# Performance work log

Hardware: AMD Instinct MI355X
Metric: run time of the kernel (lower is better)

## Reference

```python
import jax, jax.numpy as jnp
from jax import lax
import numpy as np

D_MODEL = 1024
BATCH = 8
SEQ = 4096
DEPTH = 1

MEM_LEN = 256
D_MIX = D_MODEL
DSA_HEADS = 8
DSA_HEAD_DIM = 64
IDX_HEADS = 8
IDX_DIM = 32
TOPK_MAX = 256
Q_BLOCK = 128
GLA_HEADS = 4
GLA_DK = 64
GLA_DV = 128
GLA_GATE_RANK = 16
GLA_GATE_TEMP = 16.0
GLA_CHUNK = 64
ROPE_THETA = 500000.0
ROPE_FRACTION = 4
XATTN_HEADS = 4
XATTN_HEAD_DIM = D_MODEL // XATTN_HEADS
PEER_N_KEYS = 128
PEER_N_EXPERTS = PEER_N_KEYS * PEER_N_KEYS
PEER_HEADS = 8
PEER_D_KEY = 256
PEER_TOPK = 16
PEER_BLOCK = 128
LN_EPS = 1e-5
RMS_EPS = 1e-6
DEEPNORM_ALPHA = (2.0 * DEPTH) ** 0.25
DEEPNORM_BETA = (8.0 * DEPTH) ** -0.25
IN_SPLITS = (
    DSA_HEADS * DSA_HEAD_DIM,
    DSA_HEADS * DSA_HEAD_DIM,
    DSA_HEADS * DSA_HEAD_DIM,
    IDX_HEADS * IDX_DIM,
    IDX_DIM,
    IDX_HEADS,
    GLA_HEADS * GLA_DK,
    GLA_HEADS * GLA_DK,
    GLA_HEADS * GLA_DV,
    GLA_GATE_RANK,
    GLA_HEADS * GLA_DV,
)
IN_IS_VALUE = (False, False, True, False, False, False, False, False, True, False, False)
IN_WIDTH = sum(IN_SPLITS)


def layer_norm(x, g, b):
    xf = x.astype(jnp.float32)
    mu = jnp.mean(xf, axis=-1, keepdims=True)
    var = jnp.mean(jnp.square(xf - mu), axis=-1, keepdims=True)
    return ((xf - mu) * lax.rsqrt(var + LN_EPS) * g.astype(jnp.float32) + b.astype(jnp.float32)).astype(x.dtype)


def rms_norm(x, g):
    xf = x.astype(jnp.float32)
    return xf * lax.rsqrt(jnp.mean(jnp.square(xf), axis=-1, keepdims=True) + RMS_EPS) * g.astype(jnp.float32)


def rotary_partial(x, positions):
    d = x.shape[-1]
    r = d // ROPE_FRACTION
    half = r // 2
    inv_freq = ROPE_THETA ** (-jnp.arange(half, dtype=jnp.float32) / half)
    ang = positions.astype(jnp.float32)[..., None] * inv_freq
    cos = jnp.cos(ang)[:, :, None, :]
    sin = jnp.sin(ang)[:, :, None, :]
    xf = x.astype(jnp.float32)
    x1, x2, x_pass = xf[..., :half], xf[..., half:r], xf[..., r:]
    out = jnp.concatenate([x1 * cos - x2 * sin, x2 * cos + x1 * sin, x_pass], axis=-1)
    return out.astype(x.dtype)


def dsa_attention(q, k, v, q_idx, k_idx, w_idx):
    B, S = q.shape[0], q.shape[1]
    n_sel = min(TOPK_MAX, S // 4)
    nb = S // Q_BLOCK

    def to_blocks(a):
        return jnp.moveaxis(a.reshape((B, nb, Q_BLOCK) + a.shape[2:]), 1, 0)

    k_idx_f = k_idx.astype(jnp.float32)
    key_pos = jnp.arange(S)
    b_ix = jnp.arange(B)[:, None, None]
    idx_scale = IDX_DIM ** -0.5
    w_scale = IDX_HEADS ** -0.5
    attn_scale = DSA_HEAD_DIM ** -0.5

    def block(args):
        blk, qb, qib, wb = args
        q_pos = blk * Q_BLOCK + jnp.arange(Q_BLOCK)
        causal = key_pos[None, :] <= q_pos[:, None]
        dots = jnp.einsum('bqhd,bsd->bqhs', qib.astype(jnp.float32), k_idx_f) * idx_scale
        score = jnp.einsum('bqh,bqhs->bqs', wb.astype(jnp.float32) * w_scale, jax.nn.relu(dots))
        score = jnp.where(causal[None], score, -jnp.inf)
        _, sel = lax.top_k(score, n_sel)
        valid = sel <= q_pos[None, :, None]
        k_sel = k[b_ix, sel]
        v_sel = v[b_ix, sel]
        logits = jnp.einsum('bqhd,bqkhd->bqhk', qb.astype(jnp.float32), k_sel.astype(jnp.float32)) * attn_scale
        logits = jnp.where(valid[:, :, None, :], logits, -jnp.inf)
        p = jax.nn.softmax(logits, axis=-1)
        return jnp.einsum('bqhk,bqkhd->bqhd', p.astype(v.dtype), v_sel)

    outs = lax.map(block, (jnp.arange(nb), to_blocks(q), to_blocks(q_idx), to_blocks(w_idx)))
    return jnp.moveaxis(outs, 0, 1).reshape(B, S, DSA_HEADS * DSA_HEAD_DIM)


def gla_chunked(q, k, v, log_a):
    B, S, H, dk = q.shape
    dv = v.shape[-1]
    C = GLA_CHUNK
    N = S // C

    def chunks(a):
        return a.astype(jnp.float32).reshape(B, N, C, H, a.shape[-1]).transpose(0, 3, 1, 2, 4)

    qc = chunks(q) * dk ** -0.5
    kc, vc, ac = chunks(k), chunks(v), chunks(log_a)
    bcum = jnp.cumsum(ac, axis=3)
    b_last = bcum[:, :, :, -1:, :]
    q_dec = qc * jnp.exp(bcum)
    k_inv = kc * jnp.exp(-bcum)
    k_to_end = kc * jnp.exp(b_last - bcum)
    causal = jnp.tril(jnp.ones((C, C), dtype=bool))
    attn = jnp.where(causal, jnp.einsum('bhncd,bhnsd->bhncs', q_dec, k_inv), 0.0)
    o_intra = jnp.einsum('bhncs,bhnse->bhnce', attn, vc)
    chunk_kv = jnp.einsum('bhnsd,bhnse->bhnde', k_to_end, vc)
    chunk_decay = jnp.exp(b_last[:, :, :, 0, :])

    def step(state, inp):
        decay, kv = inp
        return decay[..., None] * state + kv, state

    init = jnp.zeros((B, H, dk, dv), jnp.float32)
    _, prev = lax.scan(step, init, (jnp.moveaxis(chunk_decay, 2, 0), jnp.moveaxis(chunk_kv, 2, 0)))
    prev = jnp.moveaxis(prev, 0, 2)
    o_inter = jnp.einsum('bhncd,bhnde->bhnce', q_dec, prev)
    return (o_intra + o_inter).transpose(0, 2, 3, 1, 4).reshape(B, S, H, dv)


def hybrid_mixer(x, positions, w_in, gate_up, gate_bias, norm_g, w_out):
    B, S, _ = x.shape
    proj = jnp.einsum('bsd,de->bse', x, w_in)
    splits = np.cumsum(IN_SPLITS)[:-1].tolist()
    (q, k, v, q_idx, k_idx, w_idx, g_q, g_k, g_v, g_lr, g_r) = jnp.split(proj, splits, axis=-1)

    def heads(a, n):
        return a.reshape(B, S, n, a.shape[-1] // n)

    q = rotary_partial(heads(q, DSA_HEADS), positions)
    k = rotary_partial(heads(k, DSA_HEADS), positions)
    q_idx = rotary_partial(heads(q_idx, IDX_HEADS), positions)
    k_idx = rotary_partial(k_idx[:, :, None, :], positions)[:, :, 0, :]
    y_dsa = dsa_attention(q, k, heads(v, DSA_HEADS), q_idx, k_idx, w_idx)

    log_a = jax.nn.log_sigmoid((g_lr @ gate_up + gate_bias).astype(jnp.float32)) / GLA_GATE_TEMP
    o = gla_chunked(heads(g_q, GLA_HEADS), heads(g_k, GLA_HEADS), heads(g_v, GLA_HEADS),
                    log_a.reshape(B, S, GLA_HEADS, GLA_DK))
    o = rms_norm(o, norm_g).reshape(B, S, GLA_HEADS * GLA_DV).astype(x.dtype)
    y_gla = o * jax.nn.silu(g_r)

    y = jnp.concatenate([y_dsa, y_gla], axis=-1)
    return y @ w_out


def memory_cross_attention(x, mem, w_q, w_k, w_v, w_o):
    B, S, _ = x.shape
    M = mem.shape[1]
    q = (x @ w_q).reshape(B, S, XATTN_HEADS, XATTN_HEAD_DIM)
    k = (mem @ w_k).reshape(B, M, XATTN_HEADS, XATTN_HEAD_DIM)
    v = (mem @ w_v).reshape(B, M, XATTN_HEADS, XATTN_HEAD_DIM)
    logits = jnp.einsum('bshd,bmhd->bhsm', q.astype(jnp.float32), k.astype(jnp.float32)) * XATTN_HEAD_DIM ** -0.5
    p = jax.nn.softmax(logits, axis=-1).astype(v.dtype)
    o = jnp.einsum('bhsm,bmhd->bshd', p, v).reshape(B, S, D_MODEL)
    return o @ w_o


def peer(x, w_query, sub_keys_1, sub_keys_2, expert_down, expert_up):
    B, S, D = x.shape
    half = PEER_D_KEY // 2
    q = (x @ w_query).reshape(B, S, PEER_HEADS, PEER_D_KEY).astype(jnp.float32)
    s1 = jnp.einsum('bshd,nd->bshn', q[..., :half], sub_keys_1.astype(jnp.float32))
    s2 = jnp.einsum('bshd,nd->bshn', q[..., half:], sub_keys_2.astype(jnp.float32))
    v1, i1 = lax.top_k(s1, PEER_TOPK)
    v2, i2 = lax.top_k(s2, PEER_TOPK)
    n_cand = PEER_TOPK * PEER_TOPK
    cand = (v1[..., :, None] + v2[..., None, :]).reshape(B, S, PEER_HEADS, n_cand)
    cand_idx = (i1[..., :, None] * PEER_N_KEYS + i2[..., None, :]).reshape(B, S, PEER_HEADS, n_cand)
    top_s, pos = lax.top_k(cand, PEER_TOPK)
    experts = jnp.take_along_axis(cand_idx, pos, axis=-1)
    gates = jax.nn.softmax(top_s, axis=-1)

    T = B * S
    nb = T // PEER_BLOCK
    hk = PEER_HEADS * PEER_TOPK
    xb = x.reshape(nb, PEER_BLOCK, D)
    eb = experts.reshape(nb, PEER_BLOCK, hk)
    gb = gates.reshape(nb, PEER_BLOCK, hk)

    def block(args):
        xt, et, gt = args
        u = expert_down[et]
        act = jax.nn.gelu(jnp.einsum('td,tkd->tk', xt, u).astype(jnp.float32), approximate=False)
        vv = expert_up[et]
        return jnp.einsum('tk,tkd->td', (gt * act).astype(xt.dtype), vv)

    y = lax.map(block, (xb, eb, gb))
    return y.reshape(B, S, D)


def setup_inputs(seed: int = 0) -> dict:
    key = jax.random.key(seed)
    ks = jax.random.split(key, 24)
    f32 = jnp.float32
    nrm = lambda k, shape, scale: jax.random.normal(k, shape, f32) * scale
    col_scale = jnp.concatenate([jnp.full((n,), DEEPNORM_BETA if is_v else 1.0, f32)
                                 for n, is_v in zip(IN_SPLITS, IN_IS_VALUE)])
    return {
        "x": nrm(ks[0], (BATCH, SEQ, D_MODEL), 1.0),
        "positions": jnp.broadcast_to(jnp.arange(SEQ, dtype=jnp.int32)[None, :], (BATCH, SEQ)),
        "mem": nrm(ks[1], (BATCH, MEM_LEN, D_MODEL), 1.0),
        "w_in": nrm(ks[2], (DEPTH, D_MODEL, IN_WIDTH), D_MODEL ** -0.5) * col_scale,
        "gla_gate_up": nrm(ks[3], (DEPTH, GLA_GATE_RANK, GLA_HEADS * GLA_DK), GLA_GATE_RANK ** -0.5),
        "gla_gate_bias": nrm(ks[4], (DEPTH, GLA_HEADS * GLA_DK), 0.1),
        "gla_norm_g": 1.0 + nrm(ks[5], (DEPTH, GLA_DV), 0.01),
        "w_out": nrm(ks[6], (DEPTH, D_MIX, D_MODEL), D_MIX ** -0.5) * DEEPNORM_BETA,
        "ln_mix_g": 1.0 + nrm(ks[7], (DEPTH, D_MODEL), 0.01),
        "ln_mix_b": nrm(ks[8], (DEPTH, D_MODEL), 0.01),
        "xattn_w_q": nrm(ks[9], (DEPTH, D_MODEL, D_MODEL), D_MODEL ** -0.5),
        "xattn_w_k": nrm(ks[10], (DEPTH, D_MODEL, D_MODEL), D_MODEL ** -0.5),
        "xattn_w_v": nrm(ks[11], (DEPTH, D_MODEL, D_MODEL), D_MODEL ** -0.5) * DEEPNORM_BETA,
        "xattn_w_o": nrm(ks[12], (DEPTH, D_MODEL, D_MODEL), D_MODEL ** -0.5) * DEEPNORM_BETA,
        "ln_mem_g": 1.0 + nrm(ks[13], (DEPTH, D_MODEL), 0.01),
        "ln_mem_b": nrm(ks[14], (DEPTH, D_MODEL), 0.01),
        "peer_w_query": nrm(ks[15], (DEPTH, D_MODEL, PEER_HEADS * PEER_D_KEY), D_MODEL ** -0.5),
        "peer_sub_keys_1": nrm(ks[16], (DEPTH, PEER_N_KEYS, PEER_D_KEY // 2), (PEER_D_KEY // 2) ** -0.5),
        "peer_sub_keys_2": nrm(ks[17], (DEPTH, PEER_N_KEYS, PEER_D_KEY // 2), (PEER_D_KEY // 2) ** -0.5),
        "peer_expert_down": nrm(ks[18], (DEPTH, PEER_N_EXPERTS, D_MODEL), D_MODEL ** -0.5),
        "peer_expert_up": nrm(ks[19], (DEPTH, PEER_N_EXPERTS, D_MODEL), PEER_HEADS ** -0.5) * DEEPNORM_BETA,
        "ln_ffn_g": 1.0 + nrm(ks[20], (DEPTH, D_MODEL), 0.01),
        "ln_ffn_b": nrm(ks[21], (DEPTH, D_MODEL), 0.01),
    }


def reference(x, positions, mem, w_in, gla_gate_up, gla_gate_bias, gla_norm_g, w_out,
              ln_mix_g, ln_mix_b, xattn_w_q, xattn_w_k, xattn_w_v, xattn_w_o, ln_mem_g, ln_mem_b,
              peer_w_query, peer_sub_keys_1, peer_sub_keys_2, peer_expert_down, peer_expert_up,
              ln_ffn_g, ln_ffn_b):
# ... rest of the reference not shown
```

## Files before the change

### kernel.hip

```cpp
#include <hip/hip_runtime.h>
#include <hip/hip_cooperative_groups.h>
#include <cstdio>
#include <cmath>
namespace cg = cooperative_groups;

#define DI __device__ __forceinline__
typedef short bf16x8 __attribute__((ext_vector_type(8)));
typedef short bf16x4 __attribute__((ext_vector_type(4)));
typedef float f32x16 __attribute__((ext_vector_type(16)));
typedef float f32x4 __attribute__((ext_vector_type(4)));
typedef unsigned u32x4 __attribute__((ext_vector_type(4)));
typedef unsigned u32x2 __attribute__((ext_vector_type(2)));
typedef unsigned short u16;
typedef __bf16 bf2_t __attribute__((ext_vector_type(2)));
typedef float f2_t __attribute__((ext_vector_type(2)));

#define MFMA(a, b, c) __builtin_amdgcn_mfma_f32_32x32x16_bf16((a), (b), (c), 0, 0, 0)

constexpr int T_ = 32768;
constexpr int S_ = 4096;
constexpr int TMW = 2368;
constexpr int TM_Q = 0, TM_K = 512, TM_QI = 1024, TM_KI = 1280, TM_WI = 1312, TM_GLR = 1320, TM_GQ = 1344, TM_GK = 1600, TM_GR = 1856;
constexpr int PROJ_N = 3456;
constexpr float ALPHA = 1.189207115002721f;
// ... 149 lines not shown
      u32x4 o;
#pragma unroll
      for (int c = 0; c < 4; ++c) {
        int t = __builtin_amdgcn_cvt_pk_fp8_f32(v[c][0] * sc, v[c][1] * sc, 0, false);
        t = __builtin_amdgcn_cvt_pk_fp8_f32(v[c][2] * sc, v[c][3] * sc, t, true);
        o[c] = (unsigned)t;
      }
      *reinterpret_cast<u32x4*>(ws + (tbl ? OFF_EXU : OFF_EXD) + (size_t)row * 1024 + lane * 16) = o;
      if (lane == 0) ((float*)(ws + OFF_ESC))[r] = 1.f / sc;
    }
  }
  cvt_stream(p.sk1, (u16*)(ws + OFF_SK), (size_t)128 * 128, gtid, gn);
  cvt_stream(p.sk2, (u16*)(ws + OFF_SK) + 128 * 128, (size_t)128 * 128, gtid, gn);
  float* tile = (float*)smem;
  const int n_win = 54 * 16, n_sq = 256, n_pq = 512;
  const int total = n_win + 5 * n_sq + n_pq;
  for (int t = blockIdx.x; t < total; t += gridDim.x) {
    if (t < n_win) {
      transpose_tile<true>(p.w_in, 3384, (u16*)(ws + OFF_WIN), (t & 15) * 64, (t >> 4) * 64, tile);
    } else if (t < n_win + 5 * n_sq) {
      int u = t - n_win; int which = u >> 8; int r = u & 255;
      const float* W = which == 0 ? p.w_out : which == 1 ? p.wq : which == 2 ? p.wk : which == 3 ? p.wv : p.wo;
      size_t off = which == 0 ? OFF_WOUT : which == 1 ? OFF_WQ : which == 2 ? OFF_WK : which == 3 ? OFF_WV : OFF_WO;
      transpose_tile<false>(W, 1024, (u16*)(ws + off), (r & 15) * 64, (r >> 4) * 64, tile);
    } else {
      int r = t - n_win - 5 * n_sq;
      transpose_tile<false>(p.w_pq, 2048, (u16*)(ws + OFF_WPQ), (r & 15) * 64, (r >> 4) * 64, tile);
    }
  }
}

#define WAIT_V(n) asm volatile("s_waitcnt vmcnt(%0)" ::"n"(n) : "memory")
#define RAW_BARRIER() do { asm volatile("s_waitcnt lgkmcnt(0)" ::: "memory"); __builtin_amdgcn_s_barrier(); asm volatile("" ::: "memory"); } while (0)
constexpr int G_STAGE = 384 * 128;
DI void gemm_tile(const u16* __restrict__ X, int ldx, const u16* __restrict__ Wt, int ldw, int K, char* smem,
                  f32x16 (&acc)[2][2]) {
  const int tid = threadIdx.x, lane = tid & 63, wave = tid >> 6;
  const int fw = wave & 1, tq = wave >> 1, lr = lane & 31, lh = lane >> 5;
#pragma unroll
  for (int a = 0; a < 2; ++a)
#pragma unroll
    for (int b = 0; b < 2; ++b) acc[a][b] = zero16();
  const int nk = K / 64;
  const u16* src[6];
#pragma unroll
  for (int i = 0; i < 6; ++i) {
    const int R = 8 * (wave + 8 * i) + (lane >> 3);
    const int c = (lane & 7) ^ ((R >> 1) & 7);
    src[i] = (i < 4) ? (X + (size_t)R * ldx + c * 8) : (Wt + (size_t)(R - 256) * ldw + c * 8);
  }
#define GLDS_STAGE(slot, kt) do { _Pragma("unroll") for (int i = 0; i < 6; ++i) \
    __builtin_amdgcn_global_load_lds((const unsigned*)(src[i] + (kt) * 64), (__attribute__((address_space(3))) unsigned*)(smem + (slot) * G_STAGE + (wave + 8 * i) * 1024), 16, 0, 0); } while (0)
  int offA[2], offB[2], xa[2], xb[2];
#pragma unroll
  for (int ft = 0; ft < 2; ++ft) { const int R = 256 + fw * 64 + ft * 32 + lr; offA[ft] = R * 128; xa[ft] = (R >> 1) & 7; }
#pragma unroll
  for (int tt = 0; tt < 2; ++tt) { const int R = tq * 64 + tt * 32 + lr; offB[tt] = R * 128; xb[tt] = (R >> 1) & 7; }
  GLDS_STAGE(0, 0); GLDS_STAGE(1, 1); WAIT_V(6); RAW_BARRIER();
  int cur = 0;
  for (int kt = 0; kt < nk; ++kt) {
    const int nxt = (cur >= 1) ? cur - 1 : 2;
    if (kt + 2 < nk) GLDS_STAGE(nxt, kt + 2);
    __builtin_amdgcn_sched_barrier(0);
    const char* st = smem + cur * G_STAGE;
#pragma unroll
    for (int ks = 0; ks < 4; ++ks) {
      bf16x8 a[2], b[2];
#pragma unroll
      for (int ft = 0; ft < 2; ++ft) a[ft] = *reinterpret_cast<const bf16x8*>(st + offA[ft] + (((ks * 2 + lh) ^ xa[ft]) << 4));
#pragma unroll
      for (int tt = 0; tt < 2; ++tt) b[tt] = *reinterpret_cast<const bf16x8*>(st + offB[tt] + (((ks * 2 + lh) ^ xb[tt]) << 4));
#pragma unroll
      for (int ft = 0; ft < 2; ++ft)
#pragma unroll
        for (int tt = 0; tt < 2; ++tt) acc[ft][tt] = MFMA(a[ft], b[tt], acc[ft][tt]);
    }
    if (kt + 2 < nk) { WAIT_V(6); } else { WAIT_V(0); }
    RAW_BARRIER();
    cur = (cur == 2) ? 0 : cur + 1;
  }
#undef GLDS_STAGE
}

DI void epi_inproj(const Params& p, int tok0, int f0, f32x16 (&acc)[2][2]) {
  const int tid = threadIdx.x, lane = tid & 63, wave = tid >> 6;
  const int fw = wave & 1, tq = wave >> 1, lr = lane & 31, lh = lane >> 5;
  const int fbase = f0 + fw * 64;
  if (fbase >= 3392) return;
  u16* tm = (u16*)(p.ws + OFF_TM);
#pragma unroll
  for (int tt = 0; tt < 2; ++tt) {
    const int tok = tok0 + tq * 64 + tt * 32 + lr;
    const float posf = (float)p.positions[tok];
    const int bb = tok >> 12, ss = tok & 4095;
    if (fbase < 1024) {
#pragma unroll
      for (int r = 0; r < 4; ++r) {
        float j = (float)(4 * lh + r);
        float inv = exp2f(-j * (18.931568569324174f / 8.0f));
        float sn, cs; sincos_rad(posf * inv, sn, cs);
        float x1 = acc[0][tt][r], x2 = acc[0][tt][r + 4];
        acc[0][tt][r] = x1 * cs - x2 * sn;
        acc[0][tt][r + 4] = x2 * cs + x1 * sn;
      }
      if (fbase < 512) {
#pragma unroll
        for (int ft = 0; ft < 2; ++ft)
#pragma unroll
          for (int g = 0; g < 4; ++g)
            st4bf(tm + (size_t)tok * TMW + fbase + ft * 32 + 8 * g + 4 * lh, acc[ft][tt][4 * g], acc[ft][tt][4 * g + 1], acc[ft][tt][4 * g + 2], acc[ft][tt][4 * g + 3]);
      } else {
        u16* kfr = (u16*)(p.ws + OFF_KFR);
        const int head = (fbase - 512) >> 6, gt = ss >> 5;
#pragma unroll
        for (int ft = 0; ft < 2; ++ft)
#pragma unroll
          for (int g = 0; g < 4; ++g) {
            const int ks = ft * 2 + (g >> 1), lane2 = (g & 1) * 32 + lr;
            st4bf(kfr + ((((size_t)(bb * 8 + head) * 128 + gt) * 4 + ks) * 64 + lane2) * 8 + 4 * lh, acc[ft][tt][4 * g], acc[ft][tt][4 * g + 1], acc[ft][tt][4 * g + 2], acc[ft][tt][4 * g + 3]);
          }
      }
    } else if (fbase < 1536) {
      u16* vfr = (u16*)(p.ws + OFF_VT);
      const int head = (fbase - 1024) >> 6, gt = ss >> 5;
      const int s = lr >> 4, r16 = lr & 15, j = 4 * (r16 >> 3) + (r16 & 3), lh2 = (r16 >> 2) & 1;
#pragma unroll
      for (int ft = 0; ft < 2; ++ft)
#pragma unroll
        for (int i = 0; i < 16; ++i) {
          const int lane2 = lh2 * 32 + crow(i, lh);
          vfr[((((((size_t)(bb * 8 + head) * 128 + gt) * 2 + ft) * 2 + s) * 64 + lane2) * 8) + j] = f2bf(acc[ft][tt][i]);
        }
    } else if (fbase >= 2368 && fbase < 2880) {
      u16* vt = (u16*)(p.ws + OFF_GVT);
      const int fo = fbase - 2368;
#pragma unroll
      for (int ft = 0; ft < 2; ++ft)
#pragma unroll
        for (int i = 0; i < 16; ++i) {
          int feat = fo + ft * 32 + crow(i, lh);
          vt[((size_t)bb * 512 + feat) * 4096 + ss] = f2bf(acc[ft][tt][i]);
        }
    } else {
      int colbase;
      if (fbase < 1856) {
#pragma unroll
        for (int ft = 0; ft < 2; ++ft) {
          const bool rot = (fbase < 1792) || (ft == 0);
#pragma unroll
          for (int r = 0; r < 4; ++r) {
            float v = acc[ft][tt][r];
            float o = __shfl_xor(v, 32);
            float inv = exp2f(-(float)r * (18.931568569324174f / 4.0f));
            float sn, cs; sincos_rad(posf * inv, sn, cs);
            float res = (lh == 0) ? (v * cs - o * sn) : (v * cs + o * sn);
            acc[ft][tt][r] = rot ? res : v;
          }
        }
        colbase = fbase - 512;
      } else if (fbase < 2368) {
        colbase = fbase - 512;
      } else {
        colbase = fbase - 1024;
      }
#pragma unroll
      for (int ft = 0; ft < 2; ++ft)
#pragma unroll
        for (int g = 0; g < 4; ++g)
          st4bf(tm + (size_t)tok * TMW + colbase + ft * 32 + 8 * g + 4 * lh, acc[ft][tt][4 * g], acc[ft][tt][4 * g + 1], acc[ft][tt][4 * g + 2], acc[ft][tt][4 * g + 3]);
    }
  }
}

DI void phase_inproj(const Params& p, char* smem) {
  const int n_in = 128 * 27;
  const int total = n_in + 128;
  const u16* xb = (const u16*)(p.ws + OFF_XB);
  const u16* memb = (const u16*)(p.ws + OFF_MEMB);
  const int tid = threadIdx.x, lane = tid & 63, wave = tid >> 6;
  const int fw = wave & 1, tq = wave >> 1, lr = lane & 31, lh = lane >> 5;
  for (int t = blockIdx.x; t < total; t += gridDim.x) {
    f32x16 acc[2][2];
    if (t < n_in) {
      int mt = t / 27, nt = t % 27;
      gemm_tile(xb + (size_t)mt * 256 * 1024, 1024, (const u16*)(p.ws + OFF_WIN) + (size_t)nt * 128 * 1024, 1024, 1024, smem, acc);
      epi_inproj(p, mt * 256, nt * 128, acc);
    } else {
      int u = t - n_in; int which = u >> 6; int r = u & 63; int mt = r >> 3, nt = r & 7;
      const u16* W = (const u16*)(p.ws + (which == 0 ? OFF_WK : OFF_WV));
      gemm_tile(memb + (size_t)mt * 256 * 1024, 1024, W + (size_t)nt * 128 * 1024, 1024, 1024, smem, acc);
#pragma unroll
      for (int tt = 0; tt < 2; ++tt) {
        const int tok = mt * 256 + tq * 64 + tt * 32 + lr;
        const int bb = tok >> 8, mm = tok & 255, hh = nt >> 1, kt = mm >> 5;
        if (which == 0) {
          u16* mk = (u16*)(p.ws + OFF_MEMK);
#pragma unroll
          for (int ft = 0; ft < 2; ++ft)
#pragma unroll
            for (int g = 0; g < 4; ++g) {
              const int ks = (nt & 1) * 8 + fw * 4 + ft * 2 + (g >> 1), lane2 = (g & 1) * 32 + lr;
              st4bf(mk + ((((size_t)(bb * 4 + hh) * 8 + kt) * 16 + ks) * 64 + lane2) * 8 + 4 * lh, acc[ft][tt][4 * g], acc[ft][tt][4 * g + 1], acc[ft][tt][4 * g + 2], acc[ft][tt][4 * g + 3]);
            }
        } else {
          u16* mv = (u16*)(p.ws + OFF_MEMVT);
          const int s = lr >> 4, r16 = lr & 15, j = 4 * (r16 >> 3) + (r16 & 3), lh2 = (r16 >> 2) & 1;
#pragma unroll
          for (int ft = 0; ft < 2; ++ft) {
            const int dt = (nt & 1) * 4 + fw * 2 + ft;
#pragma unroll
            for (int i = 0; i < 16; ++i) {
              const int lane2 = lh2 * 32 + crow(i, lh);
              mv[((((((size_t)(bb * 4 + hh) * 8 + dt) * 8 + kt) * 2 + s) * 64 + lane2) * 8) + j] = f2bf(acc[ft][tt][i]);
            }
          }
        }
      }
    }
  }
}

DI void idx_scores(const bf16x8 (&qf)[8][2], const float (&wq)[8], bf16x8 k0, bf16x8 k1, float (&sc)[16]) {
#pragma unroll
  for (int i = 0; i < 16; ++i) sc[i] = 0.f;
#pragma unroll
  for (int hd = 0; hd < 8; ++hd) {
    f32x16 a = zero16();
    a = MFMA(k0, qf[hd][0], a);
    a = MFMA(k1, qf[hd][1], a);
#pragma unroll
    for (int i = 0; i < 16; ++i) sc[i] = fmaf(wq[hd], fmaxf(a[i], 0.f), sc[i]);
  }
}

DI void load_idx_q(const u16* tm, int tok, int lh, bf16x8 (&qf)[8][2], float (&wq)[8]) {
  const u16* row = tm + (size_t)tok * TMW;
#pragma unroll
  for (int hd = 0; hd < 8; ++hd)
#pragma unroll
    for (int ks = 0; ks < 2; ++ks) qf[hd][ks] = ldg8(row + TM_QI + hd * 32 + ks * 16 + lh * 8);
  bf16x8 w8 = ldg8(row + TM_WI);
#pragma unroll
  for (int hd = 0; hd < 8; ++hd) wq[hd] = bf2f((u16)w8[hd]) * 0.0625f;
}

DI int wave_incl_scan(int v, int lane) {
#pragma unroll
  for (int d = 1; d < 64; d <<= 1) {
    int t = __shfl_up(v, d);
    if (lane >= d) v += t;
  }
  return v;
}

DI void dsa_thr_item(const Params& p, int b, int qblk, char* smem) {
  unsigned* hist = (unsigned*)smem;
  unsigned* pref = (unsigned*)(smem + 32768);
  int* rank = (int*)(smem + 32768 + 128);
  const u16* tm = (const u16*)(p.ws + OFF_TM);
  const int tid = threadIdx.x, lane = tid & 63, wave = tid >> 6, lr = lane & 31, lh = lane >> 5;
  const int q0 = qblk * 32;
  u16* qi = (u16*)(smem + 33280);
  for (int i = tid; i < 32 * 32; i += 512) {
    int q = i >> 5, ch = i & 31;
    *reinterpret_cast<u32x4*>(qi + q * 296 + ch * 8) = *reinterpret_cast<const u32x4*>(tm + (size_t)(b * S_ + q0 + q) * TMW + TM_QI + ch * 8);
  }
  float wq[8];
  {
    bf16x8 w8 = ldg8(tm + (size_t)(b * S_ + q0 + lr) * TMW + TM_WI);
// ... 375 lines not shown
    }
#pragma unroll
    for (int st = 0; st < 2; ++st)
#pragma unroll
      for (int s2 = 0; s2 < 2; ++s2) {
        const u16* vp = vrow0 + (st * ct) * 32 + 16 * s2;
        vlo[st][s2] = *reinterpret_cast<const bf16x4*>(vp);
        vhi[st][s2] = *reinterpret_cast<const bf16x4*>(vp + 8);
      }
  }
  bf16x8 Qd[4];
#pragma unroll
  for (int ks = 0; ks < 4; ++ks) {
    float f[8];
#pragma unroll
    for (int j = 0; j < 8; ++j) f[j] = bf2f((u16)qraw[ks][j]) * 0.125f * __expf(bq[ks][j >> 2][j & 3]);
    Qd[ks] = pack8(f[0], f[1], f[2], f[3], f[4], f[5], f[6], f[7]);
  }
  f32x16 O = zero16();
#pragma unroll
  for (int st = 0; st < 2; ++st) {
    if (st <= ct) {
      f32x16 A = zero16();
      const int s = st * 32 + lr;
#pragma unroll
      for (int ks = 0; ks < 4; ++ks) {
        f32x4 b0 = (st == 1) ? bq[ks][0] : *reinterpret_cast<const f32x4*>(bcg + s * 64 + ks * 16 + lh * 8);
        f32x4 b1 = (st == 1) ? bq[ks][1] : *reinterpret_cast<const f32x4*>(bcg + s * 64 + ks * 16 + lh * 8 + 4);
        float f[8];
#pragma unroll
        for (int j = 0; j < 8; ++j) f[j] = bf2f((u16)kraw[st][ks][j]) * __expf(-((j < 4) ? b0[j & 3] : b1[j & 3]));
        bf16x8 Ki = pack8(f[0], f[1], f[2], f[3], f[4], f[5], f[6], f[7]);
        A = MFMA(Ki, Qd[ks], A);
      }
      float pv[16];
#pragma unroll
      for (int i = 0; i < 16; ++i) pv[i] = (st * 32 + crow(i, lh) <= ct * 32 + lr) ? A[i] : 0.f;
#pragma unroll
      for (int s2 = 0; s2 < 2; ++s2) {
        bf16x8 Pf = pack8(pv[8 * s2], pv[8 * s2 + 1], pv[8 * s2 + 2], pv[8 * s2 + 3], pv[8 * s2 + 4], pv[8 * s2 + 5], pv[8 * s2 + 6], pv[8 * s2 + 7]);
        O = MFMA(cat44(vlo[st][s2], vhi[st][s2]), Pf, O);
      }
    }
  }
#pragma unroll
  for (int ks = 0; ks < 4; ++ks) O = MFMA(sfr[ks], Qd[ks], O);
  float ss = 0.f;
#pragma unroll
  for (int i = 0; i < 16; ++i) ss += O[i] * O[i];
  ss += __shfl_xor(ss, 32);
  if (lh == 0) red[(ct * 4 + et) * 32 + lr] = ss;
  __syncthreads();
  const float tot = red[(ct * 4 + 0) * 32 + lr] + red[(ct * 4 + 1) * 32 + lr] + red[(ct * 4 + 2) * 32 + lr] + red[(ct * 4 + 3) * 32 + lr];
  const float rinv = rsqrtf(tot * (1.f / 128.f) + 1e-6f);
  const int tok = tok0 + ct * 32 + lr;
  u16* y = (u16*)(p.ws + OFF_XB);
#pragma unroll
  for (int g = 0; g < 4; ++g) {
    const int e0 = et * 32 + 8 * g + 4 * lh;
    u32x2 gr = *reinterpret_cast<const u32x2*>(tm + (size_t)tok * TMW + TM_GR + h * 128 + e0);
    f32x4 ng = *reinterpret_cast<const f32x4*>(p.norm_g + e0);
    float grv[4] = {bflo(gr[0]), bfhi(gr[0]), bflo(gr[1]), bfhi(gr[1])};
    float o[4];
#pragma unroll
    for (int r = 0; r < 4; ++r) {
      float sl = grv[r] / (1.f + __expf(-grv[r]));
      o[r] = O[4 * g + r] * rinv * ng[r] * sl;
    }
    st4bf(y + (size_t)tok * 1024 + 512 + h * 128 + e0, o[0], o[1], o[2], o[3]);
  }
  __syncthreads();
}

template <int MODE>
DI void phase_gemm(const Params& p, const u16* X, const u16* Wt, int N, const float* resid, float* outf, u16* outb, int ldo, char* smem) {
  const int ntn = N / 128;
  const int total = 128 * ntn;
  const int tid = threadIdx.x, lane = tid & 63, wave = tid >> 6;
  const int fw = wave & 1, tq = wave >> 1, lr = lane & 31, lh = lane >> 5;
  for (int t = blockIdx.x; t < total; t += gridDim.x) {
    const int mt = t / ntn, nt = t % ntn;
    f32x16 acc[2][2];
    gemm_tile(X + (size_t)mt * 256 * 1024, 1024, Wt + (size_t)nt * 128 * 1024, 1024, 1024, smem, acc);
#pragma unroll
    for (int tt = 0; tt < 2; ++tt) {
      const int tok = mt * 256 + tq * 64 + tt * 32 + lr;
#pragma unroll
      for (int ft = 0; ft < 2; ++ft)
#pragma unroll
        for (int g = 0; g < 4; ++g) {
          const int f = nt * 128 + fw * 64 + ft * 32 + 8 * g + 4 * lh;
          if (MODE == 0) {
            f32x4 r = *reinterpret_cast<const f32x4*>(resid + (size_t)tok * 1024 + f);
            f32x4 o;
#pragma unroll
            for (int k = 0; k < 4; ++k) o[k] = ALPHA * r[k] + acc[ft][tt][4 * g + k];
            *reinterpret_cast<f32x4*>(outf + (size_t)tok * 1024 + f) = o;
          } else if (MODE == 1) {
            st4bf(outb + (size_t)tok * ldo + f, acc[ft][tt][4 * g], acc[ft][tt][4 * g + 1], acc[ft][tt][4 * g + 2], acc[ft][tt][4 * g + 3]);
          } else {
            const int hh = f >> 8, fh = f & 255, ks = fh >> 4, lane2 = ((fh >> 3) & 1) * 32 + lr;
            st4bf(outb + ((((size_t)(tok >> 5) * 4 + hh) * 16 + ks) * 64 + lane2) * 8 + 4 * lh, acc[ft][tt][4 * g], acc[ft][tt][4 * g + 1], acc[ft][tt][4 * g + 2], acc[ft][tt][4 * g + 3]);
          }
        }
    }
  }
}

DI void phase_ln(const Params& p, float* h, u16* hb, const float* g, const float* bta) {
  const int lane = threadIdx.x & 63;
  const int gw = (blockIdx.x * blockDim.x + threadIdx.x) >> 6;
  const int nw = (gridDim.x * blockDim.x) >> 6;
  for (int row = gw; row < T_; row += nw) {
    float* r = h + (size_t)row * 1024;
    f32x4 v[4]; float s = 0.f;
#pragma unroll
    for (int c = 0; c < 4; ++c) { v[c] = *reinterpret_cast<const f32x4*>(r + c * 256 + lane * 4); s += v[c][0] + v[c][1] + v[c][2] + v[c][3]; }
    const float mean = wave_sum(s) * (1.f / 1024.f);
    float q = 0.f;
#pragma unroll
    for (int c = 0; c < 4; ++c)
#pragma unroll
      for (int k = 0; k < 4; ++k) { float d = v[c][k] - mean; q += d * d; }
    const float rstd = rsqrtf(wave_sum(q) * (1.f / 1024.f) + 1e-5f);
#pragma unroll
    for (int c = 0; c < 4; ++c) {
      f32x4 gg = *reinterpret_cast<const f32x4*>(g + c * 256 + lane * 4);
      f32x4 bb = *reinterpret_cast<const f32x4*>(bta + c * 256 + lane * 4);
      f32x4 o;
#pragma unroll
      for (int k = 0; k < 4; ++k) o[k] = (v[c][k] - mean) * rstd * gg[k] + bb[k];
      *reinterpret_cast<f32x4*>(r + c * 256 + lane * 4) = o;
      st4bf(hb + (size_t)row * 1024 + c * 256 + lane * 4, o[0], o[1], o[2], o[3]);
    }
  }
}

DI void phase_xattn(const Params& p) {
  const u16* qx = (const u16*)(p.ws + OFF_QX);
  const u16* mk = (const u16*)(p.ws + OFF_MEMK);
  const u16* mv = (const u16*)(p.ws + OFF_MEMVT);
  u16* ox = (u16*)(p.ws + OFF_OX);
  const int lane = threadIdx.x & 63, lr = lane & 31, lh = lane >> 5;
  const int gw = (blockIdx.x * blockDim.x + threadIdx.x) >> 6;
  const int nw = (gridDim.x * blockDim.x) >> 6;
  for (int it = gw; it < 8 * 4 * 128; it += nw) {
    const int qt = it & 127, h = (it >> 7) & 3, b = it >> 9;
    const int tok = b * S_ + qt * 32 + lr;
    f32x16 Sx[8];
#pragma unroll
    for (int kt = 0; kt < 8; ++kt) Sx[kt] = zero16();
    const u16* qrow = qx + (((size_t)(b * 128 + qt) * 4 + h) * 16) * 512 + lane * 8;
    const u16* krow = mk + (((size_t)(b * 4 + h) * 8) * 16) * 512 + lane * 8;
#pragma unroll 2
    for (int ks = 0; ks < 16; ++ks) {
      bf16x8 qf = ldg8(qrow + ks * 512);
#pragma unroll
      for (int kt = 0; kt < 8; ++kt) Sx[kt] = MFMA(ldg8(krow + (kt * 16 + ks) * 512), qf, Sx[kt]);
    }
    float mx = -INFINITY;
#pragma unroll
    for (int kt = 0; kt < 8; ++kt)
#pragma unroll
      for (int i = 0; i < 16; ++i) mx = fmaxf(mx, Sx[kt][i]);
    mx = fmaxf(mx, __shfl_xor(mx, 32));
    float ls = 0.f;
    bf16x8 Pf[8][2];
#pragma unroll
    for (int kt = 0; kt < 8; ++kt) {
      float pv[16];
#pragma unroll
      for (int i = 0; i < 16; ++i) { pv[i] = __expf((Sx[kt][i] - mx) * 0.0625f); ls += pv[i]; }
#pragma unroll
      for (int s = 0; s < 2; ++s) Pf[kt][s] = pack8(pv[8 * s], pv[8 * s + 1], pv[8 * s + 2], pv[8 * s + 3], pv[8 * s + 4], pv[8 * s + 5], pv[8 * s + 6], pv[8 * s + 7]);
    }
    ls += __shfl_xor(ls, 32);
    const float inv = 1.f / ls;
#pragma unroll 1
    for (int dt = 0; dt < 8; ++dt) {
      f32x16 o = zero16();
      const u16* vrow = mv + ((((size_t)(b * 4 + h) * 8 + dt) * 8) * 2) * 512 + lane * 8;
#pragma unroll
      for (int kt = 0; kt < 8; ++kt)
#pragma unroll
        for (int s = 0; s < 2; ++s) o = MFMA(ldg8(vrow + (kt * 2 + s) * 512), Pf[kt][s], o);
#pragma unroll
      for (int g = 0; g < 4; ++g)
        st4bf(ox + (size_t)tok * 1024 + h * 256 + dt * 32 + 8 * g + 4 * lh, o[4 * g] * inv, o[4 * g + 1] * inv, o[4 * g + 2] * inv, o[4 * g + 3] * inv);
    }
  }
}

DI void peer_topk_item(const Params& p, int tt128, int head, char* smem) {
  float* sc = (float*)smem;
  float* topv = (float*)(smem + 132096);
  unsigned char* topi = (unsigned char*)(smem + 132096 + 16384);
  const u16* pq = (const u16*)(p.ws + OFF_QX);
  const u16* sk = (const u16*)(p.ws + OFF_SK);
  const int tid = threadIdx.x, lane = tid & 63, wave = tid >> 6, lr = lane & 31, lh = lane >> 5;
  const int tok0 = tt128 * 128;
  {
    const int half = wave >> 2, kt = wave & 3;
    bf16x8 af[8];
#pragma unroll
    for (int ks = 0; ks < 8; ++ks) af[ks] = ldg8(sk + (size_t)half * 16384 + (kt * 32 + lr) * 128 + ks * 16 + lh * 8);
#pragma unroll 1
    for (int tt = 0; tt < 4; ++tt) {
      f32x16 acc = zero16();
      const u16* brow = pq + (size_t)(tok0 + tt * 32 + lr) * 2048 + head * 256 + half * 128 + lh * 8;
#pragma unroll
      for (int ks = 0; ks < 8; ++ks) acc = MFMA(af[ks], ldg8(brow + ks * 16), acc);
#pragma unroll
      for (int i = 0; i < 16; ++i) sc[(half * 128 + tt * 32 + lr) * 129 + kt * 32 + crow(i, lh)] = acc[i];
    }
  }
  __syncthreads();
  if (tid < 256) {
    float* row = sc + tid * 129;
    float gm[8]; int gi[8];
#pragma unroll
    for (int g = 0; g < 8; ++g) {
      float m = -INFINITY; int mi = g * 16;
#pragma unroll
      for (int j = 0; j < 16; ++j) { float v = row[g * 16 + j]; if (v > m) { m = v; mi = g * 16 + j; } }
      gm[g] = m; gi[g] = mi;
    }
#pragma unroll 1
    for (int r = 0; r < 16; ++r) {
      float best = gm[0]; int bg = 0; int bi = gi[0];
#pragma unroll
      for (int g = 1; g < 8; ++g) if (gm[g] > best) { best = gm[g]; bg = g; bi = gi[g]; }
      topv[tid * 16 + r] = best; topi[tid * 16 + r] = (unsigned char)bi;
      row[bi] = -INFINITY;
      float m = -INFINITY; int mi = bg * 16;
#pragma unroll
      for (int j = 0; j < 16; ++j) { float v = row[bg * 16 + j]; if (v > m) { m = v; mi = bg * 16 + j; } }
#pragma unroll
      for (int g = 0; g < 8; ++g) { gm[g] = (g == bg) ? m : gm[g]; gi[g] = (g == bg) ? mi : gi[g]; }
    }
  }
  __syncthreads();
  if (tid < 128) {
    const float* av = topv + tid * 16;
    const float* bv = topv + (128 + tid) * 16;
    const unsigned char* ai = topi + tid * 16;
    const unsigned char* bi_ = topi + (128 + tid) * 16;
    float cur[16]; int pp[16];
    const float b0 = bv[0];
#pragma unroll
    for (int i = 0; i < 16; ++i) { cur[i] = av[i] + b0; pp[i] = 0; }
    float sel[16]; int eid[16];
#pragma unroll
    for (int r = 0; r < 16; ++r) {
      float best = cur[0]; int bi = 0; int bj = pp[0];
#pragma unroll
      for (int i = 1; i < 16; ++i) if (cur[i] > best) { best = cur[i]; bi = i; bj = pp[i]; }
      sel[r] = best;
      eid[r] = (int)ai[bi] * 128 + (int)bi_[bj];
      const int nj = bj + 1;
      const float nv = (nj < 16) ? (av[bi] + bv[nj & 15]) : -INFINITY;
#pragma unroll
      for (int i = 0; i < 16; ++i) { cur[i] = (i == bi) ? nv : cur[i]; pp[i] = (i == bi) ? nj : pp[i]; }
    }
    float sum = 0.f;
    const float smax = sel[0];
#pragma unroll
    for (int r = 0; r < 16; ++r) { sel[r] = __expf(sel[r] - smax); sum += sel[r]; }
    const float inv = 1.f / sum;
    int* eo = (int*)(p.ws + OFF_EIDX) + (size_t)(tok0 + tid) * 128 + head * 16;
    float* go = (float*)(p.ws + OFF_GATE) + (size_t)(tok0 + tid) * 128 + head * 16;
#pragma unroll
    for (int r = 0; r < 16; ++r) { eo[r] = eid[r]; go[r] = sel[r] * inv; }
  }
  __syncthreads();
}

DI float dot2bf(unsigned a, unsigned b, float c) {
  return __builtin_amdgcn_fdot2_f32_bf16(__builtin_bit_cast(bf2_t, a), __builtin_bit_cast(bf2_t, b), c, false);
}

DI float reduce8(float (&part)[8], int lane) {
  float r4[4], r2[2], r1;
#pragma unroll
  for (int k = 0; k < 4; ++k) {
    float send = (lane & 1) ? part[2 * k] : part[2 * k + 1];
    float keep = (lane & 1) ? part[2 * k + 1] : part[2 * k];
    r4[k] = keep + __shfl_xor(send, 1);
  }
#pragma unroll
  for (int k = 0; k < 2; ++k) {
    float send = (lane & 2) ? r4[2 * k] : r4[2 * k + 1];
    float keep = (lane & 2) ? r4[2 * k + 1] : r4[2 * k];
    r2[k] = keep + __shfl_xor(send, 2);
  }
// ... 129 lines not shown
    }
    float s = 0.f;
#pragma unroll
    for (int i = 0; i < 16; ++i) s += v[i];
    const float mean = wave_sum(s) * (1.f / 1024.f);
    float q = 0.f;
#pragma unroll
    for (int i = 0; i < 16; ++i) { float d = v[i] - mean; q += d * d; }
    const float rstd = rsqrtf(wave_sum(q) * (1.f / 1024.f) + 1e-5f);
    float* orow = p.out + (size_t)tok * 1024 + lane * 16;
#pragma unroll
    for (int c = 0; c < 4; ++c) {
      f32x4 gg = *reinterpret_cast<const f32x4*>(p.ln_ffn_g + lane * 16 + c * 4);
      f32x4 bb = *reinterpret_cast<const f32x4*>(p.ln_ffn_b + lane * 16 + c * 4);
      f32x4 o;
#pragma unroll
      for (int k = 0; k < 4; ++k) o[k] = (v[4 * c + k] - mean) * rstd * gg[k] + bb[k];
      *reinterpret_cast<f32x4*>(orow + c * 4) = o;
    }
  }
}

constexpr size_t OFF_BAR = 166 * MiB;
DI void gbar(unsigned* ctr, unsigned target) {
  asm volatile("s_waitcnt vmcnt(0)" ::: "memory");
  __syncthreads();
  if (threadIdx.x == 0) {
    __builtin_amdgcn_fence(__ATOMIC_RELEASE, "agent");
    asm volatile("s_waitcnt vmcnt(0)" ::: "memory");
    __hip_atomic_fetch_add(ctr, 1u, __ATOMIC_RELAXED, __HIP_MEMORY_SCOPE_AGENT);
    while (__hip_atomic_load(ctr, __ATOMIC_RELAXED, __HIP_MEMORY_SCOPE_AGENT) < target) __builtin_amdgcn_s_sleep(2);
    __builtin_amdgcn_fence(__ATOMIC_ACQUIRE, "agent");
    asm volatile("s_waitcnt vmcnt(0)" ::: "memory");
  }
  __syncthreads();
}

__global__ void __launch_bounds__(512) fwd_megakernel(Params p) {
  __shared__ __attribute__((aligned(1024))) char smem[155648];
  cg::grid_group grid = cg::this_grid();
  const int G = gridDim.x;
  char* ws = p.ws;
  unsigned* bar = (unsigned*)(ws + OFF_BAR);

  phase_prep(p, smem);
  grid.sync();

  phase_inproj(p, smem);
  gbar(bar, (unsigned)(1 * G));

  for (int k = 0; k * G < 1024; ++k) {
    int j = (k & 1) ? (G - 1 - (int)blockIdx.x) : (int)blockIdx.x;
    int idx = k * G + j;
    if (idx < 1024) dsa_thr_item(p, idx & 7, 127 - (idx >> 3), smem);
  }
  for (int it = blockIdx.x; it < 2048; it += G) gla_g1_item(p, it, smem);
  gbar(bar, (unsigned)(2 * G));

  for (int k = 0; k * G < 1024; ++k) {
    int j = (k & 1) ? (G - 1 - (int)blockIdx.x) : (int)blockIdx.x;
    int idx = k * G + j;
    if (idx < 1024) dsa_attn_item(p, idx & 7, 127 - (idx >> 3), smem);
  }
  gla_scan(p);
  gbar(bar, (unsigned)(3 * G));

  for (int it = blockIdx.x; it < 2048; it += G) gla_g3_item(p, it, smem);
  gbar(bar, (unsigned)(4 * G));

  phase_gemm<0>(p, (const u16*)(ws + OFF_XB), (const u16*)(ws + OFF_WOUT), 1024, p.x, (float*)(ws + OFF_H), nullptr, 0, smem);
  gbar(bar, (unsigned)(5 * G));
  phase_ln(p, (float*)(ws + OFF_H), (u16*)(ws + OFF_HB), p.ln_mix_g, p.ln_mix_b);
  gbar(bar, (unsigned)(6 * G));

  phase_gemm<2>(p, (const u16*)(ws + OFF_HB), (const u16*)(ws + OFF_WQ), 1024, nullptr, nullptr, (u16*)(ws + OFF_QX), 1024, smem);
  gbar(bar, (unsigned)(7 * G));
  phase_xattn(p);
  gbar(bar, (unsigned)(8 * G));
  phase_gemm<0>(p, (const u16*)(ws + OFF_OX), (const u16*)(ws + OFF_WO), 1024, (const float*)(ws + OFF_H), (float*)(ws + OFF_H), nullptr, 0, smem);
  gbar(bar, (unsigned)(9 * G));
  phase_ln(p, (float*)(ws + OFF_H), (u16*)(ws + OFF_HB), p.ln_mem_g, p.ln_mem_b);
  gbar(bar, (unsigned)(10 * G));

  phase_gemm<1>(p, (const u16*)(ws + OFF_HB), (const u16*)(ws + OFF_WPQ), 2048, nullptr, nullptr, (u16*)(ws + OFF_QX), 2048, smem);
  gbar(bar, (unsigned)(11 * G));
  for (int it = blockIdx.x; it < 2048; it += G) peer_topk_item(p, it >> 3, it & 7, smem);
  gbar(bar, (unsigned)(12 * G));
  phase_peer_down(p);
  gbar(bar, (unsigned)(13 * G));
  phase_peer_ffn(p);
}

extern "C" void kernel_launch(void* const* d_in, const int* in_sizes, int n_in,
                              void* d_out, int out_size, void* d_ws, size_t ws_size,
                              hipStream_t stream) {
  static int grid_blocks = 0;
  if (!grid_blocks) {
    int dev = 0, cus = 0, per_cu = 0;
    (void)hipGetDevice(&dev);
    (void)hipDeviceGetAttribute(&cus, hipDeviceAttributeMultiprocessorCount, dev);
    (void)hipOccupancyMaxActiveBlocksPerMultiprocessor(&per_cu, fwd_megakernel, 512, 0);
    if (per_cu > 1) per_cu = 1;
    grid_blocks = cus * per_cu;
    if (grid_blocks > 256) grid_blocks = 256;
    if (ws_size < 512 * MiB) fprintf(stderr, "workspace too small: %zu\n", ws_size);
  }
  Params p{};
  p.x = (const float*)d_in[0]; p.positions = (const int*)d_in[1]; p.mem = (const float*)d_in[2]; p.w_in = (const float*)d_in[3];
  p.gate_up = (const float*)d_in[4]; p.gate_bias = (const float*)d_in[5]; p.norm_g = (const float*)d_in[6]; p.w_out = (const float*)d_in[7];
  p.ln_mix_g = (const float*)d_in[8]; p.ln_mix_b = (const float*)d_in[9];
  p.wq = (const float*)d_in[10]; p.wk = (const float*)d_in[11]; p.wv = (const float*)d_in[12]; p.wo = (const float*)d_in[13];
  p.ln_mem_g = (const float*)d_in[14]; p.ln_mem_b = (const float*)d_in[15];
  p.w_pq = (const float*)d_in[16]; p.sk1 = (const float*)d_in[17]; p.sk2 = (const float*)d_in[18];
  p.ex_down = (const float*)d_in[19]; p.ex_up = (const float*)d_in[20];
  p.ln_ffn_g = (const float*)d_in[21]; p.ln_ffn_b = (const float*)d_in[22];
  p.out = (float*)d_out; p.ws = (char*)d_ws;
  (void)hipMemsetAsync((char*)d_ws + OFF_BAR, 0, 256, stream);
  void* args[] = {&p};
  hipError_t e = hipLaunchCooperativeKernel((void*)fwd_megakernel, dim3(grid_blocks), dim3(512), args, 0, stream);
  if (e != hipSuccess) fprintf(stderr, "cooperative launch failed: %s (grid %d)\n", hipGetErrorString(e), grid_blocks);
}
```

Before: 3.698 ms.

## Stage GEMM epilogues through LDS for coalesced stores; fragment-layout PEER query

GEMM epilogues for the in-projection token-major outputs and the residual/bf16 modes now write accumulators to a per-wave LDS scratch, then read them back row-wise so each row is written with coalesced 16-byte stores. Before, scattered per-lane rows were stored directly. The PEER query GEMM gets a new mode that writes its output in MFMA fragment order, so the top-k scoring can load B operands contiguously per lane. This adds LDS traffic and an extra __syncthreads per tile, and the LDS scratch reuses the GEMM staging buffer.

New measurement: 3.634 ms. About the same (-1.7%).

```diff
diff --git a/kernel.hip b/kernel.hip
--- a/kernel.hip
+++ b/kernel.hip
@@ -255,12 +255,34 @@
 #undef GLDS_STAGE
 }
 
-DI void epi_inproj(const Params& p, int tok0, int f0, f32x16 (&acc)[2][2]) {
+DI void store_tm_rows(f32x16 (&acc)[2][2], char* smem, u16* tm, int tokbase, int col) {
+  const int lane = threadIdx.x & 63, wave = threadIdx.x >> 6, lr = lane & 31, lh = lane >> 5;
+  float* wl = (float*)(smem + wave * 17408);
+#pragma unroll
+  for (int tt = 0; tt < 2; ++tt)
+#pragma unroll
+    for (int ft = 0; ft < 2; ++ft)
+#pragma unroll
+      for (int g = 0; g < 4; ++g) {
+        f32x4 v = {acc[ft][tt][4 * g], acc[ft][tt][4 * g + 1], acc[ft][tt][4 * g + 2], acc[ft][tt][4 * g + 3]};
+        *reinterpret_cast<f32x4*>(wl + (tt * 32 + lr) * 68 + ft * 32 + 8 * g + 4 * lh) = v;
+      }
+  const int ch = lane & 15, r0 = lane >> 4;
+#pragma unroll 4
+  for (int k = 0; k < 16; ++k) {
+    const int row = r0 + 4 * k;
+    f32x4 v = *reinterpret_cast<const f32x4*>(wl + row * 68 + ch * 4);
+    st4bf(tm + (size_t)(tokbase + row) * TMW + col + ch * 4, v[0], v[1], v[2], v[3]);
+  }
+}
+
+DI void epi_inproj(const Params& p, int tok0, int f0, f32x16 (&acc)[2][2], char* smem) {
   const int tid = threadIdx.x, lane = tid & 63, wave = tid >> 6;
   const int fw = wave & 1, tq = wave >> 1, lr = lane & 31, lh = lane >> 5;
   const int fbase = f0 + fw * 64;
   if (fbase >= 3392) return;
   u16* tm = (u16*)(p.ws + OFF_TM);
+  int tmcol = -1;
 #pragma unroll
   for (int tt = 0; tt < 2; ++tt) {
     const int tok = tok0 + tq * 64 + tt * 32 + lr;
@@ -277,11 +299,7 @@
         acc[0][tt][r + 4] = x2 * cs + x1 * sn;
       }
       if (fbase < 512) {
-#pragma unroll
-        for (int ft = 0; ft < 2; ++ft)
-#pragma unroll
-          for (int g = 0; g < 4; ++g)
-            st4bf(tm + (size_t)tok * TMW + fbase + ft * 32 + 8 * g + 4 * lh, acc[ft][tt][4 * g], acc[ft][tt][4 * g + 1], acc[ft][tt][4 * g + 2], acc[ft][tt][4 * g + 3]);
+        tmcol = fbase;
       } else {
         u16* kfr = (u16*)(p.ws + OFF_KFR);
         const int head = (fbase - 512) >> 6, gt = ss >> 5;
@@ -315,7 +333,6 @@
           vt[((size_t)bb * 512 + feat) * 4096 + ss] = f2bf(acc[ft][tt][i]);
         }
     } else {
-      int colbase;
       if (fbase < 1856) {
 #pragma unroll
         for (int ft = 0; ft < 2; ++ft) {
@@ -330,19 +347,15 @@
             acc[ft][tt][r] = rot ? res : v;
           }
         }
-        colbase = fbase - 512;
+        tmcol = fbase - 512;
       } else if (fbase < 2368) {
-        colbase = fbase - 512;
+        tmcol = fbase - 512;
       } else {
-        colbase = fbase - 1024;
-      }
-#pragma unroll
-      for (int ft = 0; ft < 2; ++ft)
-#pragma unroll
-        for (int g = 0; g < 4; ++g)
-          st4bf(tm + (size_t)tok * TMW + colbase + ft * 32 + 8 * g + 4 * lh, acc[ft][tt][4 * g], acc[ft][tt][4 * g + 1], acc[ft][tt][4 * g + 2], acc[ft][tt][4 * g + 3]);
-    }
-  }
+        tmcol = fbase - 1024;
+      }
+    }
+  }
+  if (tmcol >= 0) store_tm_rows(acc, smem, tm, tok0 + tq * 64, tmcol);
 }
 
 DI void phase_inproj(const Params& p, char* smem) {
@@ -357,7 +370,8 @@
     if (t < n_in) {
       int mt = t / 27, nt = t % 27;
       gemm_tile(xb + (size_t)mt * 256 * 1024, 1024, (const u16*)(p.ws + OFF_WIN) + (size_t)nt * 128 * 1024, 1024, 1024, smem, acc);
-      epi_inproj(p, mt * 256, nt * 128, acc);
+      epi_inproj(p, mt * 256, nt * 128, acc, smem);
+      __syncthreads();
     } else {
       int u = t - n_in; int which = u >> 6; int r = u & 63; int mt = r >> 3, nt = r & 7;
       const u16* W = (const u16*)(p.ws + (which == 0 ? OFF_WK : OFF_WV));
@@ -899,27 +913,53 @@
     const int mt = t / ntn, nt = t % ntn;
     f32x16 acc[2][2];
     gemm_tile(X + (size_t)mt * 256 * 1024, 1024, Wt + (size_t)nt * 128 * 1024, 1024, 1024, smem, acc);
-#pragma unroll
-    for (int tt = 0; tt < 2; ++tt) {
-      const int tok = mt * 256 + tq * 64 + tt * 32 + lr;
-#pragma unroll
-      for (int ft = 0; ft < 2; ++ft)
-#pragma unroll
-        for (int g = 0; g < 4; ++g) {
-          const int f = nt * 128 + fw * 64 + ft * 32 + 8 * g + 4 * lh;
-          if (MODE == 0) {
-            f32x4 r = *reinterpret_cast<const f32x4*>(resid + (size_t)tok * 1024 + f);
-            f32x4 o;
-#pragma unroll
-            for (int k = 0; k < 4; ++k) o[k] = ALPHA * r[k] + acc[ft][tt][4 * g + k];
-            *reinterpret_cast<f32x4*>(outf + (size_t)tok * 1024 + f) = o;
-          } else if (MODE == 1) {
-            st4bf(outb + (size_t)tok * ldo + f, acc[ft][tt][4 * g], acc[ft][tt][4 * g + 1], acc[ft][tt][4 * g + 2], acc[ft][tt][4 * g + 3]);
-          } else {
-            const int hh = f >> 8, fh = f & 255, ks = fh >> 4, lane2 = ((fh >> 3) & 1) * 32 + lr;
-            st4bf(outb + ((((size_t)(tok >> 5) * 4 + hh) * 16 + ks) * 64 + lane2) * 8 + 4 * lh, acc[ft][tt][4 * g], acc[ft][tt][4 * g + 1], acc[ft][tt][4 * g + 2], acc[ft][tt][4 * g + 3]);
+    if (MODE == 0 || MODE == 1) {
+      float* wl = (float*)(smem + wave * 17408);
+#pragma unroll
+      for (int tt = 0; tt < 2; ++tt)
+#pragma unroll
+        for (int ft = 0; ft < 2; ++ft)
+#pragma unroll
+          for (int g = 0; g < 4; ++g) {
+            f32x4 v = {acc[ft][tt][4 * g], acc[ft][tt][4 * g + 1], acc[ft][tt][4 * g + 2], acc[ft][tt][4 * g + 3]};
+            *reinterpret_cast<f32x4*>(wl + (tt * 32 + lr) * 68 + ft * 32 + 8 * g + 4 * lh) = v;
           }
+      const int ch = lane & 15, r0 = lane >> 4;
+      const int f = nt * 128 + fw * 64 + ch * 4;
+#pragma unroll 4
+      for (int k = 0; k < 16; ++k) {
+        const int row = r0 + 4 * k;
+        const int tok = mt * 256 + tq * 64 + row;
+        f32x4 v = *reinterpret_cast<const f32x4*>(wl + row * 68 + ch * 4);
+        if (MODE == 0) {
+          f32x4 r = *reinterpret_cast<const f32x4*>(resid + (size_t)tok * 1024 + f);
+          f32x4 o;
+#pragma unroll
+          for (int j = 0; j < 4; ++j) o[j] = ALPHA * r[j] + v[j];
+          *reinterpret_cast<f32x4*>(outf + (size_t)tok * 1024 + f) = o;
+        } else {
+          st4bf(outb + (size_t)tok * ldo + f, v[0], v[1], v[2], v[3]);
         }
+      }
+      __syncthreads();
+    } else {
+#pragma unroll
+      for (int tt = 0; tt < 2; ++tt) {
+        const int tok = mt * 256 + tq * 64 + tt * 32 + lr;
+#pragma unroll
+        for (int ft = 0; ft < 2; ++ft)
+#pragma unroll
+          for (int g = 0; g < 4; ++g) {
+            const int f = nt * 128 + fw * 64 + ft * 32 + 8 * g + 4 * lh;
+            if (MODE == 2) {
+              const int hh = f >> 8, fh = f & 255, ks = fh >> 4, lane2 = ((fh >> 3) & 1) * 32 + lr;
+              st4bf(outb + ((((size_t)(tok >> 5) * 4 + hh) * 16 + ks) * 64 + lane2) * 8 + 4 * lh, acc[ft][tt][4 * g], acc[ft][tt][4 * g + 1], acc[ft][tt][4 * g + 2], acc[ft][tt][4 * g + 3]);
+            } else {
+              const int hh = f >> 8, fq = f & 127, half = (f >> 7) & 1, ks = fq >> 4, lane2 = ((fq >> 3) & 1) * 32 + lr;
+              st4bf(outb + (((((size_t)(tok >> 5) * 8 + hh) * 2 + half) * 8 + ks) * 64 + lane2) * 8 + 4 * lh, acc[ft][tt][4 * g], acc[ft][tt][4 * g + 1], acc[ft][tt][4 * g + 2], acc[ft][tt][4 * g + 3]);
+            }
+          }
+      }
     }
   }
 }
@@ -1024,9 +1064,9 @@
 #pragma unroll 1
     for (int tt = 0; tt < 4; ++tt) {
       f32x16 acc = zero16();
-      const u16* brow = pq + (size_t)(tok0 + tt * 32 + lr) * 2048 + head * 256 + half * 128 + lh * 8;
-#pragma unroll
-      for (int ks = 0; ks < 8; ++ks) acc = MFMA(af[ks], ldg8(brow + ks * 16), acc);
+      const u16* brow = pq + (((((size_t)(tok0 >> 5) + tt) * 8 + head) * 2 + half) * 8) * 512 + lane * 8;
+#pragma unroll
+      for (int ks = 0; ks < 8; ++ks) acc = MFMA(af[ks], ldg8(brow + ks * 512), acc);
 #pragma unroll
       for (int i = 0; i < 16; ++i) sc[(half * 128 + tt * 32 + lr) * 129 + kt * 32 + crow(i, lh)] = acc[i];
     }
@@ -1322,7 +1362,7 @@
   phase_ln(p, (float*)(ws + OFF_H), (u16*)(ws + OFF_HB), p.ln_mem_g, p.ln_mem_b);
   gbar(bar, (unsigned)(10 * G));
 
-  phase_gemm<1>(p, (const u16*)(ws + OFF_HB), (const u16*)(ws + OFF_WPQ), 2048, nullptr, nullptr, (u16*)(ws + OFF_QX), 2048, smem);
+  phase_gemm<5>(p, (const u16*)(ws + OFF_HB), (const u16*)(ws + OFF_WPQ), 2048, nullptr, nullptr, (u16*)(ws + OFF_QX), 2048, smem);
   gbar(bar, (unsigned)(11 * G));
   for (int it = blockIdx.x; it < 2048; it += G) peer_topk_item(p, it >> 3, it & 7, smem);
   gbar(bar, (unsigned)(12 * G));
```
